# Kernel optimization log

Hardware: AMD Instinct MI355X
Metric: run time of the kernel (lower is better)

## Reference

```python
"""Hybrid decoder layer: macaron half-step SwiGLU FFN -> parallel head groups
(sliding-window GQA with attention sinks + ALiBi | stick-breaking attention)
sharing one combined input projection and one output projection -> second
half-step SwiGLU FFN -> final RMSNorm.

Input  x: (BATCH, SEQ, D_MODEL) float32
Output y: (BATCH, SEQ, D_MODEL) float32
"""
import jax, jax.numpy as jnp
from jax import lax

D_MODEL = 2048
BATCH = 16
SEQ = 2048
DEPTH = 1

HEAD_DIM = 64
N_SWA_HEADS = 16
N_SWA_KV = 4
N_SB_HEADS = 16
WINDOW = 128
BLOCK = 128
D_FF = 5504
EPS = 1e-6

SWA_Q = N_SWA_HEADS * HEAD_DIM
SWA_KV = N_SWA_KV * HEAD_DIM
SB_W = N_SB_HEADS * HEAD_DIM
MIX_W = SWA_Q + SB_W
IN_W = SWA_Q + 2 * SWA_KV + 3 * SB_W


def rmsnorm(x, g):
    xf = x.astype(jnp.float32)
    y = xf * lax.rsqrt(jnp.mean(xf * xf, axis=-1, keepdims=True) + EPS)
    return (y * g.astype(jnp.float32)).astype(x.dtype)


def swiglu(h, w_gate, w_up, w_down):
    return (jax.nn.silu(h @ w_gate) * (h @ w_up)) @ w_down


def alibi_slopes(n_heads):
    i = jnp.arange(1, n_heads + 1, dtype=jnp.float32)
    return jnp.exp2(-8.0 * i / n_heads)


def swa_sink_attention(q, k, v, sinks):
    """q: (B,S,H,D), k,v: (B,S,Hkv,D), sinks: (H,). Banded blocks: each 128-query
    block reads its own key block and the previous one."""
    B, S, H, D = q.shape
    Hkv = k.shape[2]
    G = H // Hkv
    nb = S // BLOCK
    qb = q.reshape(B, nb, BLOCK, Hkv, G, D)
    kb = k.reshape(B, nb, BLOCK, Hkv, D)
    vb = v.reshape(B, nb, BLOCK, Hkv, D)
    pad = ((0, 0), (1, 0), (0, 0), (0, 0), (0, 0))
    kk = jnp.concatenate([jnp.pad(kb[:, :-1], pad), kb], axis=2)
    vv = jnp.concatenate([jnp.pad(vb[:, :-1], pad), vb], axis=2)
    s = jnp.einsum('bnqhgd,bnkhd->bnhgqk', qb, kk).astype(jnp.float32) * (D ** -0.5)
    q_pos = jnp.arange(BLOCK)[:, None] + BLOCK
    k_pos = jnp.arange(2 * BLOCK)[None, :]
    dist = q_pos - k_pos
    valid = (dist >= 0) & (dist < WINDOW)
    blk = jnp.arange(nb)[:, None, None]
    valid = valid[None] & ((blk > 0) | (k_pos[None] >= BLOCK))
    slopes = alibi_slopes(H).reshape(Hkv, G)
    s = s - slopes[:, :, None, None] * dist.astype(jnp.float32)
    s = jnp.where(valid[None, :, None, None], s, -jnp.inf)
    sink = jnp.broadcast_to(sinks.astype(jnp.float32).reshape(1, 1, Hkv, G, 1, 1),
                            s.shape[:-1] + (1,))
    p = jax.nn.softmax(jnp.concatenate([s, sink], axis=-1), axis=-1)[..., :-1]
    o = jnp.einsum('bnhgqk,bnkhd->bnqhgd', p.astype(v.dtype), vv)
    return o.reshape(B, S, H * D)


def stick_breaking_attention(q, k, v):
    """q,k,v: (B,S,H,D). A[t,s] = sigmoid(z_ts) * prod_{s<j<t} (1 - sigmoid(z_tj)),
    strictly causal, swept over 128-query blocks against all keys."""
    B, S, H, D = q.shape
    nb = S // BLOCK
    qb = q.reshape(B, nb, BLOCK, H, D).transpose(1, 0, 2, 3, 4)
    k_pos = jnp.arange(S)

    def one_block(args):
        q_blk, n = args
        z = jnp.einsum('bqhd,bkhd->bhqk', q_blk, k).astype(jnp.float32) * (D ** -0.5)
        q_pos = n * BLOCK + jnp.arange(BLOCK)
        mask = k_pos[None, :] < q_pos[:, None]
        log_beta = jax.nn.log_sigmoid(z)
        log_1m = jnp.where(mask, jax.nn.log_sigmoid(-z), 0.0)
        after = lax.cumsum(log_1m, axis=3, reverse=True) - log_1m
        a = jnp.where(mask, jnp.exp(log_beta + after), 0.0)
        return jnp.einsum('bhqk,bkhd->bqhd', a.astype(v.dtype), v)

    o = lax.map(one_block, (qb, jnp.arange(nb)))
    return o.transpose(1, 0, 2, 3, 4).reshape(B, S, H * D)


def setup_inputs(seed: int = 0) -> dict:
    key = jax.random.key(seed)
    ks = jax.random.split(key, 16)
    L = DEPTH

    def w(k, shape, fan_in):
        return jax.random.normal(k, shape, jnp.float32) * (fan_in ** -0.5)

    def gain(k, shape):
        return 1.0 + 0.02 * jax.random.normal(k, shape, jnp.float32)

    return {
        "x": jax.random.normal(ks[0], (BATCH, SEQ, D_MODEL), jnp.float32),
        "ffn1_norm": gain(ks[1], (L, D_MODEL)),
        "ffn1_w_gate": w(ks[2], (L, D_MODEL, D_FF), D_MODEL),
        "ffn1_w_up": w(ks[3], (L, D_MODEL, D_FF), D_MODEL),
        "ffn1_w_down": w(ks[4], (L, D_FF, D_MODEL), D_FF),
        "mix_norm": gain(ks[5], (L, D_MODEL)),
        "w_in": w(ks[6], (L, D_MODEL, IN_W), D_MODEL),
        "swa_sinks": jax.random.normal(ks[7], (L, N_SWA_HEADS), jnp.float32),
        "swa_out_norm": gain(ks[8], (L, SWA_Q)),
        "sb_out_norm": gain(ks[9], (L, SB_W)),
        "w_out": w(ks[10], (L, MIX_W, D_MODEL), MIX_W),
        "ffn2_norm": gain(ks[11], (L, D_MODEL)),
        "ffn2_w_gate": w(ks[12], (L, D_MODEL, D_FF), D_MODEL),
        "ffn2_w_up": w(ks[13], (L, D_MODEL, D_FF), D_MODEL),
        "ffn2_w_down": w(ks[14], (L, D_FF, D_MODEL), D_FF),
        "final_norm": gain(ks[15], (D_MODEL,)),
    }


def reference(x, ffn1_norm, ffn1_w_gate, ffn1_w_up, ffn1_w_down, mix_norm, w_in,
              swa_sinks, swa_out_norm, sb_out_norm, w_out, ffn2_norm, ffn2_w_gate,
              ffn2_w_up, ffn2_w_down, final_norm):
    B, S, _ = x.shape
    for l in range(DEPTH):
        x = x + 0.5 * swiglu(rmsnorm(x, ffn1_norm[l]), ffn1_w_gate[l], ffn1_w_up[l], ffn1_w_down[l])

        h = rmsnorm(x, mix_norm[l])
        proj = h @ w_in[l]
        o1 = SWA_Q
        o2 = o1 + SWA_KV
        o3 = o2 + SWA_KV
        o4 = o3 + SB_W
        o5 = o4 + SB_W
        qa = proj[..., :o1].reshape(B, S, N_SWA_HEADS, HEAD_DIM)
        ka = proj[..., o1:o2].reshape(B, S, N_SWA_KV, HEAD_DIM)
        va = proj[..., o2:o3].reshape(B, S, N_SWA_KV, HEAD_DIM)
        qb = proj[..., o3:o4].reshape(B, S, N_SB_HEADS, HEAD_DIM)
        kb = proj[..., o4:o5].reshape(B, S, N_SB_HEADS, HEAD_DIM)
        vb = proj[..., o5:].reshape(B, S, N_SB_HEADS, HEAD_DIM)

        ya = swa_sink_attention(qa, ka, va, swa_sinks[l])
        yb = stick_breaking_attention(qb, kb, vb)

        y = jnp.concatenate([rmsnorm(ya, swa_out_norm[l]), rmsnorm(yb, sb_out_norm[l])], axis=-1)
        x = x + y @ w_out[l]

        x = x + 0.5 * swiglu(rmsnorm(x, ffn2_norm[l]), ffn2_w_gate[l], ffn2_w_up[l], ffn2_w_down[l])
    return rmsnorm(x, final_norm)
```

## Files before the change

### kernel.hip

```cpp
#include <hip/hip_runtime.h>
#include <hip/hip_cooperative_groups.h>
#include <cstdio>
#include <cstdint>
#include <type_traits>
namespace cg = cooperative_groups;
namespace pg8 {
#define PG8_LAS __attribute__((address_space(3)))
typedef unsigned short bf16_t;
typedef short bf16x8 __attribute__((ext_vector_type(8)));
typedef float f32x4 __attribute__((ext_vector_type(4)));
typedef unsigned u32x4 __attribute__((ext_vector_type(4)));
typedef int i32x4 __attribute__((ext_vector_type(4)));
typedef int i32x8 __attribute__((ext_vector_type(8)));
constexpr int BM = 256, BK = 64, HALF = 128, HTB = HALF * BK * 2  , STAGE_BYTES = 8 * HTB, NXCD = 8, WGM = 8;

__host__ __device__ __forceinline__ int lds_byte(int r, int c) { const int st = (r >> 4) * 2 + (c >> 5), rr = r & 15, cc = c & 31, ob = rr * 64 + cc * 2; return st * 1024 + (ob ^ (((ob >> 9) & 1) << 5)); }
__host__ __device__ __forceinline__ void stage_rc(int b, int& R, int& C) { const int st = b / 1024, sb = b % 1024, swz = sb ^ (((sb >> 9) & 1) << 5); R = (st >> 1) * 16 + swz / 64; C = (st & 1) * 32 + (swz % 64) / 2; }
__host__ __device__ __forceinline__ int perm32(int rho) { const int n = rho >> 4, i = rho & 15; return 8 * (i >> 2) + 4 * n + (i & 3); }

struct Unit { int pm, pn, ty; };
__host__ __device__ __forceinline__ int invperm32(int s) { return 16 * ((s >> 2) & 1) + 4 * (s >> 3) + (s & 3); }
struct Gemm { const bf16_t* A; const bf16_t* Bt; int M, N, K, ld, blk; };

struct StaticOrder {
    int nM, nN, nwg, G, c, rev;
    __host__ __device__ void init(int M, int N, int G_, int c_, int rev_ = 0) { nM = M / BM; nN = N / BM; nwg = nM * nN; G = G_; c = c_; rev = rev_; }
    __host__ __device__ bool next(int i, Unit& u) const {
        const long L = (long)i * G + c; if (L >= nwg) return false;
        u.ty = 0; map((int)L, u); return true;
    }
    __host__ __device__ void map(int L, Unit& u) const {
        int wgid = L; { const int q = nwg / NXCD, r = nwg % NXCD, xcd = wgid % NXCD, off = wgid / NXCD; wgid = (xcd < r ? xcd * (q + 1) : r * (q + 1) + (xcd - r) * q) + off; }
        const int nig = WGM * nN, gid = wgid / nig, fm = gid * WGM, gsz = (nM - fm) < WGM ? (nM - fm) : WGM;
        u.pm = fm + ((wgid % nig) % gsz); u.pn = (wgid % nig) / gsz; if (rev) u.pm = nM - 1 - u.pm;
    }
    __device__ __forceinline__ const char* pa(const Gemm& g, const Unit& u, size_t tstep) const { return (const char*)g.A + (size_t)u.pm * tstep; }
    __device__ __forceinline__ const char* pb(const Gemm& g, const Unit& u, size_t tstep) const { return (const char*)g.Bt + (size_t)u.pn * tstep; }
    __device__ __forceinline__ void a_ready(const Unit&) const {}
    __device__ __forceinline__ void done(const Unit&) const {}
};

__device__ __forceinline__ unsigned cvt_pk_bf16(float lo, float hi) { unsigned r; asm volatile("v_cvt_pk_bf16_f32 %0, %1, %2" : "=v"(r) : "v"(lo), "v"(hi)); return r; }
typedef float f32x2 __attribute__((ext_vector_type(2)));
typedef unsigned u32x2 __attribute__((ext_vector_type(2)));
typedef float f32x2 __attribute__((ext_vector_type(2)));
__device__ __forceinline__ unsigned pk4_fp8(float a, float b, float c, float d) {
    a = fminf(fmaxf(a, -448.f), 448.f); b = fminf(fmaxf(b, -448.f), 448.f); c = fminf(fmaxf(c, -448.f), 448.f); d = fminf(fmaxf(d, -448.f), 448.f);
    unsigned w = 0; w = __builtin_amdgcn_cvt_pk_fp8_f32(a, b, w, false); w = __builtin_amdgcn_cvt_pk_fp8_f32(c, d, w, true); return w; }
__device__ __forceinline__ float silu_mul(float g, float u) { return g * __builtin_amdgcn_rcpf(1.0f + __builtin_amdgcn_exp2f(-1.4426950408889634f * g)) * u; }

struct EpiSwiglu {
    static constexpr bool PERM = true, AFTER_DRAIN = false, MIDHOOK = false;
    bf16_t* O; int ldc; const float* ssq; float oscale; int nt_blk;
    __device__ __forceinline__ void operator()(const f32x4 (&acc)[2][2][4][2], const Unit& u, int wr, int wc, int fr, int fq) const {
        const int row0 = u.pm * BM + wr * 64 + fr, col0 = u.pn * HALF + wc * 32 + 8 * fq;
#pragma unroll
        for (int ai = 0; ai < 2; ++ai)
#pragma unroll
            for (int m = 0; m < 4; ++m) {
                bf16_t* rowp = nt_blk ? O + (((size_t)u.pm * nt_blk + (col0 >> 6)) * 2 + ai) * (HALF * BK) + (lds_byte(wr * 64 + fr + m * 16, col0 & 63) >> 1)
                                      : O + (size_t)(row0 + ai * HALF + m * 16) * ldc + col0;
                const float rs = (ssq ? rsqrtf(ssq[row0 + ai * HALF + m * 16] * (1.f / 2048.f) + 1e-6f) : 1.f) * oscale;
                const float nrl = -1.4426950408889634f * rs, rs2 = rs * rs;
                u32x4 w;
#pragma unroll
                for (int n = 0; n < 2; ++n)
// ... 97 lines not shown
};

template <bool MID, bool BASE16, bool F32OUT, bool W16, bool W8> struct EpiResidStat {
    static constexpr bool PERM = true, AFTER_DRAIN = false, MIDHOOK = MID;
    const void* base; float* out; bf16_t* xb16; unsigned char* xb8; float* ssq; float scale; const float* ssqy;
    __device__ __forceinline__ void mid(f32x4 (&acc)[2][2][4][2], const Unit& u, int wr, int wc, int fr, int fq) const {
#pragma unroll
        for (int ai = 0; ai < 2; ++ai)
#pragma unroll
            for (int m = 0; m < 4; ++m) { const int r = u.pm * BM + ai * HALF + wr * 64 + m * 16 + fr; const f32x2 sy = *(const f32x2*)(ssqy + 2 * r);
                const float ratio = rsqrtf(sy.x * (1.f / 1024.f) + 1e-6f) * sqrtf(sy.y * (1.f / 1024.f) + 1e-6f);
#pragma unroll
                for (int bj = 0; bj < 2; ++bj)
#pragma unroll
                    for (int n = 0; n < 2; ++n) acc[ai][bj][m][n] *= ratio; }
    }
    __device__ __forceinline__ void operator()(const f32x4 (&acc)[2][2][4][2], const Unit& u, int wr, int wc, int fr, int fq) const {
        const int col0 = u.pn * BM + wc * 32 + 8 * fq;
#pragma unroll
        for (int ai = 0; ai < 2; ++ai) {
            u32x4 b16[4][2]; f32x4 b32[4][2][2]; float sy[4];
#pragma unroll
            for (int m = 0; m < 4; ++m) { const int r = u.pm * BM + ai * HALF + wr * 64 + m * 16 + fr; const size_t off = (size_t)r * 2048 + col0;
                if (MID) sy[m] = ssqy[2 * r + 1];
#pragma unroll
                for (int bj = 0; bj < 2; ++bj) { const size_t o = off + bj * HALF;
                    if constexpr (BASE16) b16[m][bj] = *(const u32x4*)((const bf16_t*)base + o);
                    else { b32[m][bj][0] = *(const f32x4*)((const float*)base + o); b32[m][bj][1] = *(const f32x4*)((const float*)base + o + 4); } } }
#pragma unroll
            for (int m = 0; m < 4; ++m) { const int r = u.pm * BM + ai * HALF + wr * 64 + m * 16 + fr; const size_t off = (size_t)r * 2048 + col0;
                float sc = scale; if (MID) sc *= rsqrtf(sy[m] * (1.f / 1024.f) + 1e-6f);
                float s = 0.f;
#pragma unroll
                for (int bj = 0; bj < 2; ++bj) { const size_t o = off + bj * HALF;
                    f32x4 bs0, bs1;
                    if constexpr (BASE16) { const u32x4 bw = b16[m][bj];
                        bs0 = (f32x4){__uint_as_float(bw.x << 16), __uint_as_float(bw.x & 0xffff0000u), __uint_as_float(bw.y << 16), __uint_as_float(bw.y & 0xffff0000u)};
                        bs1 = (f32x4){__uint_as_float(bw.z << 16), __uint_as_float(bw.z & 0xffff0000u), __uint_as_float(bw.w << 16), __uint_as_float(bw.w & 0xffff0000u)}; }
                    else { bs0 = b32[m][bj][0]; bs1 = b32[m][bj][1]; }
                    const f32x4 v0 = bs0 + acc[ai][bj][m][0] * sc, v1 = bs1 + acc[ai][bj][m][1] * sc;
                    if constexpr (F32OUT) { *(f32x4*)(out + o) = v0; *(f32x4*)(out + o + 4) = v1; }
                    s += ((v0[0] * v0[0] + v0[1] * v0[1]) + (v0[2] * v0[2] + v0[3] * v0[3])) + ((v1[0] * v1[0] + v1[1] * v1[1]) + (v1[2] * v1[2] + v1[3] * v1[3]));
                    if constexpr (W16) { u32x4 w; w.x = cvt_pk_bf16(v0[0], v0[1]); w.y = cvt_pk_bf16(v0[2], v0[3]); w.z = cvt_pk_bf16(v1[0], v1[1]); w.w = cvt_pk_bf16(v1[2], v1[3]); *(u32x4*)(xb16 + o) = w; }
                    if constexpr (W8) { u32x2 w; w.x = pk4_fp8(v0[0], v0[1], v0[2], v0[3]); w.y = pk4_fp8(v1[0], v1[1], v1[2], v1[3]); *(u32x2*)(xb8 + o) = w; } }
                s += __shfl_xor(s, 16); s += __shfl_xor(s, 32);
                if (fq == 0) __hip_atomic_fetch_add(ssq + r, s, __ATOMIC_RELAXED, __HIP_MEMORY_SCOPE_AGENT); }
            asm volatile("" ::: "memory");
        }
    }
};
template <bool F> struct Frags { bf16x8 At[4][2], B0[2][2], B1[2][2]; };
template <> struct Frags<true> { i32x8 At[4], B0[2], B1[2]; };
template <class Epi, class Sched, bool ALIGN_EPI = false, bool SP2 = false, bool FP8 = false>
__device__ __forceinline__ void gemm_phase(PG8_LAS unsigned char* lds, const Gemm g, const Sched& S, const Epi& E) {
    int tid_ = threadIdx.x; asm volatile("" : "+v"(tid_));
    const int tid = tid_, wid = __builtin_amdgcn_readfirstlane(tid >> 6), lane = tid & 63, wr = wid >> 2, wc = wid & 3, fr = lane & 15, fq = lane >> 4;
    const int K = g.K, nt = K / BK, LD = g.blk ? BK : g.ld;
    unsigned voffA[2], voffB[2];
#pragma unroll
    for (int i = 0; i < 2; ++i) { int R, C; stage_rc(tid * 16 + i * 8192, R, C); const int Rb = Epi::PERM ? ((R & ~31) + perm32(R & 31)) : R;
        voffA[i] = (unsigned)(R * LD + C) * 2u; voffB[i] = (unsigned)(Rb * LD + C) * 2u;
        if (g.blk == 2) { voffA[i] = (unsigned)(tid * 16 + i * 8192); voffB[i] = voffA[i]; } }
    const size_t kstep = g.blk ? (size_t)BM * BK * 2 : (size_t)(BK * 2);
    const size_t hstep = (size_t)HALF * LD * 2;
    const size_t tstep = g.blk ? (size_t)nt * BM * BK * 2 : 2 * hstep;
    const unsigned ldsw = (unsigned)wid * 1024u;
    const int aoff = lds_byte(wr * 64 + fr, fq * 8), boff = lds_byte(wc * 32 + fr, fq * 8);
#define PG8_SA(b, h) (((b) * 2 + (h)) * HTB)
#define PG8_SB(b, h) ((4 + (b) * 2 + (h)) * HTB)
#define PG8_STAGE(bufoff, gbase, voff) do { _Pragma("unroll") for (int _i = 0; _i < 2; ++_i) \
        __builtin_amdgcn_global_load_lds((const unsigned*)((const char*)(gbase) + (voff)[_i]), (PG8_LAS unsigned*)(lds + (bufoff) + ldsw + _i * 8192), 16, 0, 0); } while (0)
#define PG8_LDA(dst, b, h) do { if constexpr (FP8) { _Pragma("unroll") for (int m = 0; m < 4; ++m) dst[m] = __builtin_shufflevector(*(const PG8_LAS i32x4*)(lds + PG8_SA(b, h) + aoff + m * 2048), *(const PG8_LAS i32x4*)(lds + PG8_SA(b, h) + aoff + m * 2048 + 1024), 0, 1, 2, 3, 4, 5, 6, 7); } \
    else { _Pragma("unroll") for (int m = 0; m < 4; ++m) _Pragma("unroll") for (int k = 0; k < 2; ++k) dst[m][k] = *(const PG8_LAS bf16x8*)(lds + PG8_SA(b, h) + aoff + m * 2048 + k * 1024); } } while (0)
#define PG8_LDB(dst, b, h) do { if constexpr (FP8) { _Pragma("unroll") for (int n = 0; n < 2; ++n) dst[n] = __builtin_shufflevector(*(const PG8_LAS i32x4*)(lds + PG8_SB(b, h) + boff + n * 2048), *(const PG8_LAS i32x4*)(lds + PG8_SB(b, h) + boff + n * 2048 + 1024), 0, 1, 2, 3, 4, 5, 6, 7); } \
    else { _Pragma("unroll") for (int n = 0; n < 2; ++n) _Pragma("unroll") for (int k = 0; k < 2; ++k) dst[n][k] = *(const PG8_LAS bf16x8*)(lds + PG8_SB(b, h) + boff + n * 2048 + k * 1024); } } while (0)
#define PG8_CAT(x) __builtin_shufflevector(__builtin_bit_cast(i32x4, (x)[0]), __builtin_bit_cast(i32x4, (x)[1]), 0, 1, 2, 3, 4, 5, 6, 7)
#define PG8_MMA(ai, bj, At, Bt) do { __builtin_amdgcn_s_setprio(1); if constexpr (FP8) { _Pragma("unroll") for (int m = 0; m < 4; ++m) _Pragma("unroll") for (int n = 0; n < 2; ++n) \
        asm volatile("v_mfma_f32_16x16x128_f8f6f4 %0, %1, %2, %0" : "+v"(acc[ai][bj][m][n]) : "v"(Bt[n]), "v"(At[m])); } else { \
        _Pragma("unroll") for (int m = 0; m < 4; ++m) _Pragma("unroll") for (int n = 0; n < 2; ++n) _Pragma("unroll") for (int k = 0; k < 2; ++k) \
        acc[ai][bj][m][n] = __builtin_amdgcn_mfma_f32_16x16x32_bf16(Bt[n][k], At[m][k], acc[ai][bj][m][n], 0, 0, 0); } __builtin_amdgcn_s_setprio(0); } while (0)
#define PG8_WAIT_V(n) asm volatile("s_waitcnt vmcnt(" #n ")" ::: "memory")
#define PG8_WAIT_L(n) asm volatile("s_waitcnt lgkmcnt(" #n ")" ::: "memory")
#define PG8_BAR __builtin_amdgcn_s_barrier()
#define PG8_SCHED __builtin_amdgcn_sched_barrier(0)
    Unit cur, nxt; int ui = 0;
    if (!S.next(0, cur)) return;
    f32x4 acc[2][2][4][2];
#pragma unroll
    for (int a = 0; a < 2; ++a)
#pragma unroll
        for (int b = 0; b < 2; ++b)
#pragma unroll
            for (int m = 0; m < 4; ++m)
#pragma unroll
                for (int n = 0; n < 2; ++n) acc[a][b][m][n] = (f32x4){0.f, 0.f, 0.f, 0.f};
    Frags<FP8> frg_; auto& At = frg_.At; auto& B0 = frg_.B0; auto& B1 = frg_.B1;
    const char* cA = S.pa(g, cur, tstep); const char* cB = S.pb(g, cur, tstep);
    S.a_ready(cur);
    if constexpr (SP2) {
        PG8_STAGE(PG8_SB(0, 0), cB, voffB); PG8_STAGE(PG8_SB(0, 1), cB + hstep, voffB); PG8_STAGE(PG8_SA(0, 0), cA, voffA); PG8_STAGE(PG8_SA(0, 1), cA + hstep, voffA);
        if (wr == 1) PG8_BAR;
        PG8_WAIT_V(2); PG8_BAR;
        PG8_STAGE(PG8_SB(1, 0), cB + kstep, voffB); PG8_STAGE(PG8_SA(1, 0), cA + kstep, voffA); PG8_STAGE(PG8_SB(1, 1), cB + hstep + kstep, voffB);
        PG8_WAIT_V(6); PG8_BAR;
    } else {
        PG8_STAGE(PG8_SB(0, 0), cB, voffB); PG8_STAGE(PG8_SA(0, 0), cA, voffA); PG8_STAGE(PG8_SB(0, 1), cB + hstep, voffB); PG8_STAGE(PG8_SA(0, 1), cA + hstep, voffA);
        if (wr == 1) PG8_BAR;
        PG8_WAIT_V(4); PG8_BAR;
        PG8_STAGE(PG8_SB(1, 0), cB + kstep, voffB); PG8_STAGE(PG8_SA(1, 0), cA + kstep, voffA); PG8_STAGE(PG8_SB(1, 1), cB + hstep + kstep, voffB);
// ... 231 lines not shown
    for (int d0 = 0; d0 < 4; ++d0) { p0 = MFMA32(kf[d0], qr[d0], p0); p1 = MFMA32(kf[4 + d0], qr[d0], p1); }
#pragma unroll
    for (int r = 0; r < 16; ++r) { z[r] = p0[r]; z[16 + r] = p1[r]; }
}
template <int BLK> __device__ __forceinline__ void sb_block(f32x16 (&o)[2], float& carry, const f32x16& p, const bf16x8 (&vf)[8], int a, bool diag, int qpos, int hi) {
    float u[16], be[16];
#pragma unroll
    for (int i = 0; i < 16; ++i) { const float e = __builtin_amdgcn_exp2f(fminf(p[i], 126.f)); const float uu = __builtin_amdgcn_rcpf(1.0f + e); u[i] = uu; be[i] = e * uu; }
    if (diag) {
#pragma unroll
        for (int i = 0; i < 16; ++i) { const int key = 64 * a + 32 * BLK + crow(i, hi); if (key >= qpos) { u[i] = 1.f; be[i] = 0.f; } }
    }
    float X[16], T[4], oth[4], PS[4], SS[4];
#pragma unroll
    for (int k = 0; k < 4; ++k) { const float x2 = u[4 * k + 3], x1 = x2 * u[4 * k + 2], x0 = x1 * u[4 * k + 1]; X[4 * k + 3] = 1.f; X[4 * k + 2] = x2; X[4 * k + 1] = x1; X[4 * k] = x0; T[k] = x0 * u[4 * k]; }
#pragma unroll
    for (int k = 0; k < 4; ++k) { oth[k] = __shfl_xor(T[k], 32); PS[k] = T[k] * oth[k]; }
    SS[3] = carry;
#pragma unroll
    for (int k = 2; k >= 0; --k) SS[k] = SS[k + 1] * PS[k + 1];
    carry = SS[0] * PS[0];
    float A[16];
#pragma unroll
    for (int k = 0; k < 4; ++k) { const float R = hi ? SS[k] : SS[k] * oth[k];
        A[4 * k + 3] = be[4 * k + 3] * R; A[4 * k + 2] = be[4 * k + 2] * (X[4 * k + 2] * R); A[4 * k + 1] = be[4 * k + 1] * (X[4 * k + 1] * R); A[4 * k] = be[4 * k] * (X[4 * k] * R); }
#pragma unroll
    for (int j = 0; j < 2; ++j) { u32x4 w; w.x = pk2(A[8 * j], A[8 * j + 1]); w.y = pk2(A[8 * j + 2], A[8 * j + 3]); w.z = pk2(A[8 * j + 4], A[8 * j + 5]); w.w = pk2(A[8 * j + 6], A[8 * j + 7]);
        const bf16x8 pa = __builtin_bit_cast(bf16x8, w); o[0] = MFMA32(pa, vf[(2 * BLK + j) * 2], o[0]); o[1] = MFMA32(pa, vf[(2 * BLK + j) * 2 + 1], o[1]); }
}
__device__ __forceinline__ void sb_tile(f32x16 (&o)[2], float& carry, const bf16x8 (&kf)[8], const bf16x8 (&vf)[8], const bf16x8 (&qr)[4], int a, bool diag, int qpos, int hi) {
    f32x16 p0 = {}, p1 = {};
#pragma unroll
    for (int d0 = 0; d0 < 4; ++d0) { p1 = MFMA32(kf[4 + d0], qr[d0], p1); p0 = MFMA32(kf[d0], qr[d0], p0); }
    sb_block<1>(o, carry, p1, vf, a, diag, qpos, hi);
    sb_block<0>(o, carry, p0, vf, a, diag, qpos, hi);
}
__device__ __forceinline__ void store_o(const f32x16 (&o)[2], bf16_t* Yp  , float* ssqp  , LAS unsigned char* stg, int lane) {
    const int dl = lane & 31, hi = lane >> 5;
    LAS bf16_t* st = (LAS bf16_t*)stg;
#pragma unroll
    for (int d0 = 0; d0 < 2; ++d0)
#pragma unroll
        for (int r = 0; r < 16; ++r) { const unsigned w = pk2(o[d0][r], 0.f); st[crow(r, hi) * 64 + d0 * 32 + dl] = (bf16_t)(w & 0xffffu); }
    asm volatile("s_waitcnt lgkmcnt(0)" ::: "memory");
#pragma unroll
    for (int i = 0; i < 4; ++i) { const int row = i * 8 + (lane >> 3), ch = lane & 7; const u32x4 v = *(const LAS u32x4*)(st + row * 64 + ch * 8); *(u32x4*)(Yp + (size_t)row * 2048 + ch * 8) = v;
        float s = 0.f;
#pragma unroll
        for (int e = 0; e < 4; ++e) { const float a = bf_lo(v[e]), b = bf_hi(v[e]); s += a * a + b * b; }
        s += __shfl_xor(s, 1); s += __shfl_xor(s, 2); s += __shfl_xor(s, 4);
        if (ch == 0) __hip_atomic_fetch_add(ssqp + 2 * row, s, __ATOMIC_RELAXED, __HIP_MEMORY_SCOPE_AGENT); }
    asm volatile("s_waitcnt lgkmcnt(0)" ::: "memory");
}
__device__ __forceinline__ void sb_item(int b, int h, int c, const bf16_t* __restrict__ Q, const bf16_t* __restrict__ KF, const bf16_t* __restrict__ VF, bf16_t* Y, float* ssqy, LAS unsigned char* stg, int lane) {
    const int r32 = lane & 31, hi = lane >> 5, q0 = 32 * c, qpos = q0 + r32;
    const bf16_t* Qrow = Q + (size_t)(b * SEQ + qpos) * 2048 + 1024 + h * 64;
    bf16x8 qr[4];
#pragma unroll
    for (int d0 = 0; d0 < 4; ++d0) qr[d0] = *(const bf16x8*)(Qrow + d0 * 16 + hi * 8);
    const bf16_t* Kb = KF + (size_t)(b * NKVH + 4 + h) * 131072; const bf16_t* Vb = VF + (size_t)(b * NKVH + 4 + h) * 131072;
    f32x16 o[2]; o[0] = f32x16{}; o[1] = f32x16{};
    float carry = 1.f;
    bool diag = true;
    bf16x8 kc[8], kn[8], vf[8];
    int a = c >> 1;
    load_k(kc, Kb, a, lane);
#pragma unroll 1
    for (;;) {
        load_v(vf, Vb, a, lane);
        load_k(kn, Kb, a > 0 ? a - 1 : 0, lane);
        sb_tile(o, carry, kc, vf, qr, a, diag, qpos, hi); diag = false;
        if (a == 0) break;
        if (__all(carry < 1.17549435e-38f)) break;
        --a;
#pragma unroll
        for (int i = 0; i < 8; ++i) kc[i] = kn[i];
    }
    store_o(o, Y + (size_t)(b * SEQ + q0) * 2048 + 1024 + h * 64, ssqy + (size_t)(b * SEQ + q0) * 2 + 1, stg, lane);
}
__device__ __forceinline__ void swa_item(int b, int h, int c, const bf16_t* __restrict__ Q, const bf16_t* __restrict__ KF, const bf16_t* __restrict__ VF, bf16_t* Y, float* ssqy, float sink2, float slope2, LAS unsigned char* stg, int lane) {
    const int r32 = lane & 31, hi = lane >> 5, q0 = 32 * c, qpos = q0 + r32, kv = h >> 2;
    const bf16_t* Qrow = Q + (size_t)(b * SEQ + qpos) * 2048 + h * 64;
    bf16x8 qr[4];
#pragma unroll
    for (int d0 = 0; d0 < 4; ++d0) qr[d0] = *(const bf16x8*)(Qrow + d0 * 16 + hi * 8);
    const bf16_t* Kb = KF + (size_t)(b * NKVH + kv) * 131072; const bf16_t* Vb = VF + (size_t)(b * NKVH + kv) * 131072;
    f32x16 o[2]; o[0] = f32x16{}; o[1] = f32x16{};
    float m = sink2, l = hi ? 0.f : 1.f;
    const int ah = c >> 1;
    bf16x8 kc[8], kn[8], vf[8];
    int a = (ah >= 2 ? ah - 2 : 0);
    load_k(kc, Kb, a, lane);
#pragma unroll 1
    for (;;) {
        load_v(vf, Vb, a, lane);
        load_k(kn, Kb, a < ah ? a + 1 : ah, lane);
        float z[32]; qk_tile(z, kc, qr);
        const float dbase = (float)(qpos - 64 * a - 4 * hi);
        float rm = -INFINITY;
#pragma unroll
        for (int i = 0; i < 32; ++i) { const float dist = dbase - (float)(32 * (i >> 4) + ((i & 15) & 3) + 8 * ((i & 15) >> 2));
            float s = z[i] - slope2 * dist; s = (dist >= 0.f && dist < 128.f) ? s : -INFINITY; z[i] = s; rm = fmaxf(rm, s); }
        rm = fmaxf(rm, __shfl_xor(rm, 32));
        const float mn = fmaxf(m, rm), f = __builtin_amdgcn_exp2f(m - mn); m = mn;
        float A[32]; float ls = 0.f;
#pragma unroll
        for (int i = 0; i < 32; ++i) { A[i] = __builtin_amdgcn_exp2f(z[i] - mn); ls += A[i]; }
        l = l * f + ls;
#pragma unroll
        for (int r = 0; r < 16; ++r) { const float fr_ = __shfl(f, crow(r, hi)); o[0][r] *= fr_; o[1][r] *= fr_; }
        pv_acc(o, A, vf);
        if (a == ah) break;
        ++a;
#pragma unroll
        for (int i = 0; i < 8; ++i) kc[i] = kn[i];
    }
    l += __shfl_xor(l, 32);
    const float inv = 1.0f / l;
#pragma unroll
    for (int r = 0; r < 16; ++r) { const float ir = __shfl(inv, crow(r, hi)); o[0][r] *= ir; o[1][r] *= ir; }
    store_o(o, Y + (size_t)(b * SEQ + q0) * 2048 + h * 64, ssqy + (size_t)(b * SEQ + q0) * 2, stg, lane);
}

#define XB_TMO      128
#define XB_XCNT(j)  (256  + 64 * (j))
#define XB_XSUB(j)  (1280 + 64 * (j))
#define XB_XGEN(j)  (2304 + 64 * (j))
#define XB_TOP      3328
#define XB_TOPGEN   3392
#define XCD_BAR_WORDS 3456
#define XB_SPIN_CAP (1u << 18)

__device__ __forceinline__ unsigned xb_ld(unsigned* p)              { return __hip_atomic_load(p, __ATOMIC_RELAXED, __HIP_MEMORY_SCOPE_AGENT); }
__device__ __forceinline__ unsigned xb_add(unsigned* p, unsigned v) { return __hip_atomic_fetch_add(p, v, __ATOMIC_RELAXED, __HIP_MEMORY_SCOPE_AGENT); }
__device__ __forceinline__ unsigned xb_xcc_id() { return (unsigned)__builtin_amdgcn_s_getreg((3 << 11) | 20) & 0xFu; }
#define XB_SPIN(cond, bar) do { unsigned _sp = 0; while (cond) { __builtin_amdgcn_s_sleep(1); \
    if ((++_sp & 255u) == 0u) { if (xb_ld(&(bar)[XB_TMO])) break; if (_sp > XB_SPIN_CAP) { atomicAdd(&(bar)[XB_TMO], 1u); break; } } } } while (0)

struct XcdBarrier {
    unsigned* bar; unsigned x;
    volatile LAS unsigned* st;
};

__device__ __forceinline__ XcdBarrier xcd_barrier_post(unsigned* bar, volatile LAS unsigned* st) {
    XcdBarrier b; b.bar = bar; b.x = xb_xcc_id(); b.st = st;
    if (threadIdx.x == 0) (void)xb_add(&bar[XB_XCNT(b.x)], 1u);
    return b;
}
__device__ __forceinline__ void xcd_barrier_complete(unsigned* bar, unsigned x, unsigned& nloc, unsigned& nx) {
    const unsigned G = gridDim.x * gridDim.y * gridDim.z;
    unsigned sum, cnt, mine, sp = 0u;
    for (;;) {
        sum = 0u; cnt = 0u; mine = 0u;
#pragma unroll
        for (unsigned j = 0; j < 16; ++j) { const unsigned c = xb_ld(&bar[XB_XCNT(j)]); sum += c; cnt += (c > 0u) ? 1u : 0u; mine = (j == x) ? c : mine; }
        if (sum == G) break;
        __builtin_amdgcn_s_sleep(1);
        if ((++sp & 255u) == 0u) { if (xb_ld(&bar[XB_TMO])) break; if (sp > XB_SPIN_CAP) { atomicAdd(&bar[XB_TMO], 1u); break; } }
    }
    nloc = mine > 0u ? mine : 1u; nx = cnt > 0u ? cnt : 1u;
}

__device__ __forceinline__ void xcd_barrier(const XcdBarrier& b) {
    asm volatile("s_waitcnt vmcnt(0)" ::: "memory");
    __syncthreads();
    if (threadIdx.x == 0) {
        unsigned* bar = b.bar;
        __builtin_amdgcn_s_waitcnt(0);
        unsigned nloc = b.st[0], nx = b.st[1];
        if (nloc == 0u) { xcd_barrier_complete(bar, b.x, nloc, nx); b.st[0] = nloc; b.st[1] = nx; }
        const unsigned old = xb_add(&bar[XB_XSUB(b.x)], 1u);
        const unsigned gen = old / nloc;
        if (old + 1u == (gen + 1u) * nloc) {
            __builtin_amdgcn_fence(__ATOMIC_RELEASE, "agent");
            asm volatile("s_waitcnt vmcnt(0)" ::: "memory");
            const unsigned og = xb_add(&bar[XB_TOP], 1u);
            const unsigned tg = og / nx;
            if (og + 1u == (tg + 1u) * nx) xb_add(&bar[XB_TOPGEN], 1u);
            else XB_SPIN(xb_ld(&bar[XB_TOPGEN]) == tg, bar);
            __builtin_amdgcn_fence(__ATOMIC_ACQUIRE, "agent");
            xb_add(&bar[XB_XGEN(b.x)], 1u);
            asm volatile("s_waitcnt vmcnt(0)" ::: "memory");
        } else {
            XB_SPIN(xb_ld(&bar[XB_XGEN(b.x)]) == gen, bar);
            __builtin_amdgcn_fence(__ATOMIC_ACQUIRE, "agent");
            asm volatile("s_waitcnt vmcnt(0)" ::: "memory");
        }
    }
    __syncthreads();
}

struct Args { const float* in[16]; float* out; unsigned char* ws; };
__global__ void __launch_bounds__(NWAVES * 64, 2) hybrid_fwd(Args args) {
    extern __shared__ __attribute__((aligned(16))) unsigned char lds_raw[];
    LAS unsigned char* lds = (LAS unsigned char*)lds_raw;
    cg::grid_group grid = cg::this_grid();
    volatile LAS unsigned* bst = (volatile LAS unsigned*)(lds + LDS_STAGE);
    if (threadIdx.x < 2) bst[threadIdx.x] = 0u;
    __syncthreads();
    const XcdBarrier xbar = xcd_barrier_post((unsigned*)(args.ws + WS_CTL), bst);
    const int tid = threadIdx.x, lane = tid & 63, wave = __builtin_amdgcn_readfirstlane(tid >> 6);
    const int G = gridDim.x, gw = blockIdx.x * NWAVES + wave, NGW = G * NWAVES;
    unsigned char* ws = args.ws;
    const float* x = args.in[0];
    float* out = args.out;
    bf16_t* WGU1 = (bf16_t*)(ws + WS_WGU1); bf16_t* WD1 = (bf16_t*)(ws + WS_WD1); bf16_t* WIN = (bf16_t*)(ws + WS_WIN); bf16_t* WOUT = (bf16_t*)(ws + WS_WOUT);
    bf16_t* WGU2 = (bf16_t*)(ws + WS_WGU2); bf16_t* WD2 = (bf16_t*)(ws + WS_WD2);
    bf16_t* HN = (bf16_t*)(ws + WS_HN); bf16_t* HB = (bf16_t*)(ws + WS_H); bf16_t* QB = (bf16_t*)(ws + WS_Q); bf16_t* KF = (bf16_t*)(ws + WS_KF); bf16_t* VF = (bf16_t*)(ws + WS_VF);
    bf16_t* YB = (bf16_t*)(ws + WS_Y);
    float* ssq1 = (float*)(ws + WS_SSQ); float* ssq2 = ssq1 + MTOK; float* ssqy = ssq2 + MTOK; float* ssq3 = ssqy + 2 * MTOK;
    unsigned char* X2F8 = ws + WS_X2F8; bf16_t* X2B = (bf16_t*)(ws + WS_X2B);

    {
        constexpr int I_GU = 43 * 32, I_DN = 16 * 86, I_IN = 36 * 32, I_OUT = 16 * 32;
        constexpr int NITEMS = 4 * I_GU + 2 * I_DN + I_IN + I_OUT;
        for (int it = gw; it < NITEMS; it += NGW) {
            int r = it;
            if (r < I_GU) { transpose_item(args.in[2], DM, DFF, WGU1, 1, r, lane); continue; } r -= I_GU;
            if (r < I_GU) { transpose_item(args.in[3], DM, DFF, WGU1, 2, r, lane); continue; } r -= I_GU;
            if (r < I_DN) { transpose_item(args.in[4], DFF, DM, WD1, 0, r, lane, nullptr, nullptr, 0, DFF / 64); continue; } r -= I_DN;
            if (r < I_IN) { transpose_item(args.in[6], DM, 4608, WIN, 3, r, lane, args.in[5]); continue; } r -= I_IN;
            if (r < I_OUT) { transpose_item(args.in[10], DM, DM, WOUT, 0, r, lane, args.in[8], args.in[9]); continue; } r -= I_OUT;
            if (r < I_GU) { transpose_item<true>(args.in[12], DM, DFF, WGU2, 1, r, lane, args.in[11]); continue; } r -= I_GU;
            if (r < I_GU) { transpose_item<true>(args.in[13], DM, DFF, WGU2, 2, r, lane, args.in[11]); continue; } r -= I_GU;
            transpose_item(args.in[14], DFF, DM, WD2, 0, r, lane, nullptr, nullptr, 0, DFF / 64);
        }
        for (int m = gw; m < MTOK; m += NGW) rms_row_bf16(x + (size_t)m * DM, args.in[1], HN + (size_t)m * DM, lane);
        for (int i = blockIdx.x * (NWAVES * 64) + tid; i < 5 * MTOK; i += G * NWAVES * 64) ssq1[i] = 0.f;
    }
    grid.sync();
    {
        pg8::Gemm g{HN, WGU1, MTOK, 2 * DFF, DM, DM, 0}; pg8::StaticOrder S; S.init(MTOK, 2 * DFF, G, (int)blockIdx.x);
        pg8::EpiSwiglu E{HB, LDH, nullptr, 1.0f, DFF / 64};
        pg8::gemm_phase<pg8::EpiSwiglu, pg8::StaticOrder, true, true>(lds, g, S, E);
    }
    xcd_barrier(xbar);
    {
        pg8::Gemm g{HB, WD1, MTOK, DM, DFF, LDH, 2}; pg8::StaticOrder S; S.init(MTOK, DM, G, (int)blockIdx.x, 1);
        pg8::EpiResidStat<false, false, false, true, false> E{x, nullptr, HN, nullptr, ssq1, 0.5f, nullptr};
        pg8::gemm_phase<pg8::EpiResidStat<false, false, false, true, false>, pg8::StaticOrder, false, true>(lds, g, S, E);
    }
    xcd_barrier(xbar);
    {
        pg8::Gemm g{HN, WIN, MTOK, NQK, DM, DM, 0}; pg8::InProjOrder S; S.init(MTOK, NQK, NVT, G, (int)blockIdx.x, HN, WIN, DM);
        pg8::EpiInProj E{pg8::EpiQK{QB, KF, QSCALE, ssq1}, pg8::EpiVT{VF, ssq1}};
        pg8::gemm_phase<pg8::EpiInProj, pg8::InProjOrder, true, true>(lds, g, S, E);
    }
    xcd_barrier(xbar);
    for (int pi = gw; pi < NBATCH * 16 * 8; pi += NGW) {
        const int bh = pi >> 3, s = pi & 7, b = bh >> 4, h = bh & 15;
#pragma unroll 1
        for (int i = 0; i < 8; ++i) { const int c = 16 * (i >> 1) + ((i & 1) ? 15 - s : s); sb_item(b, h, c, QB, KF, VF, YB, ssqy, lds + wave * 4096, lane); }
        const float sink2 = args.in[7][h] * LOG2E, slope2 = __builtin_amdgcn_exp2f(-0.5f * (float)(h + 1)) * LOG2E;
#pragma unroll 1
        for (int i = 0; i < 8; ++i) { const int c = 16 * (i >> 1) + ((i & 1) ? 15 - s : s); swa_item(b, h, c, QB, KF, VF, YB, ssqy, sink2, slope2, lds + wave * 4096, lane); }
    }
    xcd_barrier(xbar);
    {
        pg8::Gemm g{YB, WOUT, MTOK, DM, DM, DM, 0}; pg8::StaticOrder S; S.init(MTOK, DM, G, (int)blockIdx.x);
        pg8::EpiResidStat<true, true, false, true, true> E{HN, nullptr, X2B, X2F8, ssq2, 1.0f, ssqy};
        pg8::gemm_phase<pg8::EpiResidStat<true, true, false, true, true>, pg8::StaticOrder, false, true>(lds, g, S, E);
    }
    xcd_barrier(xbar);
    {
        pg8::Gemm g{(const bf16_t*)X2F8, WGU2, MTOK, 2 * DFF, DM / 2, DM / 2, 0}; pg8::StaticOrder S; S.init(MTOK, 2 * DFF, G, (int)blockIdx.x);
        pg8::EpiSwiglu E{HB, LDH, ssq2, 1.0f / W8_SCALE, DFF / 64};
        pg8::gemm_phase<pg8::EpiSwiglu, pg8::StaticOrder, true, true, true>(lds, g, S, E);
    }
    xcd_barrier(xbar);
    {
        pg8::Gemm g{HB, WD2, MTOK, DM, DFF, LDH, 2}; pg8::StaticOrder S; S.init(MTOK, DM, G, (int)blockIdx.x, 1);
        pg8::EpiResidStat<false, true, false, true, false> E{X2B, nullptr, HN, nullptr, ssq3, 0.5f, nullptr};
        pg8::gemm_phase<pg8::EpiResidStat<false, true, false, true, false>, pg8::StaticOrder, false, true>(lds, g, S, E);
    }
    xcd_barrier(xbar);
    for (int m = gw; m < MTOK; m += NGW) final_row(HN + (size_t)m * DM, ssq3[m], args.in[15], out + (size_t)m * DM, lane);
}

extern "C" void kernel_launch(void* const* d_in, const int* in_sizes, int n_in, void* d_out, int out_size, void* d_ws, size_t ws_size, hipStream_t stream) {
    static int grid_blocks = 0;
    if (grid_blocks == 0) {
        if (n_in != 16 || in_sizes[0] != MTOK * DM || out_size != MTOK * DM || ws_size < WS_END) {
            fprintf(stderr, "kernel_launch: unexpected shapes (n_in %d in0 %d out %d ws %zu)\n", n_in, n_in > 0 ? in_sizes[0] : -1, out_size, ws_size); grid_blocks = -1; return; }
        int dev = 0, cus = 0, per_cu = 0;
        hipGetDevice(&dev);
        hipDeviceGetAttribute(&cus, hipDeviceAttributeMultiprocessorCount, dev);
        hipFuncSetAttribute((const void*)hybrid_fwd, hipFuncAttributeMaxDynamicSharedMemorySize, LDS_BYTES);
        hipOccupancyMaxActiveBlocksPerMultiprocessor(&per_cu, (const void*)hybrid_fwd, NWAVES * 64, LDS_BYTES);
        if (per_cu < 1) { fprintf(stderr, "kernel_launch: occupancy query says %d blocks/CU\n", per_cu); per_cu = 1; }
        grid_blocks = cus * per_cu;
    }
    if (grid_blocks < 0) return;
    if (hipMemsetAsync((char*)d_ws + WS_CTL, 0, CTL_BYTES, stream) != hipSuccess) { fprintf(stderr, "kernel_launch: hipMemsetAsync failed\n"); return; }
    Args a{};
    for (int i = 0; i < 16; ++i) a.in[i] = (const float*)d_in[i];
    a.out = (float*)d_out; a.ws = (unsigned char*)d_ws;
    void* kargs[] = {&a};
    hipError_t e = hipLaunchCooperativeKernel((const void*)hybrid_fwd, dim3(grid_blocks), dim3(NWAVES * 64), kargs, LDS_BYTES, stream);
    if (e != hipSuccess) fprintf(stderr, "cooperative launch failed: %s (grid %d)\n", hipGetErrorString(e), grid_blocks);
}
```

Before: 4.347 ms.

## Shrink attention tiles to 32 keys, skip idle rescales, recompute lane ids

Sliding-window and stick-breaking attention now walk 32-key blocks instead of 64-key ones, double-buffering both K and V fragments. The sliding-window loop applies masks only on edge blocks and rescales the output only when the running max grows. Lane and thread ids are recomputed with mbcnt instead of held in registers, which aims to cut register pressure and raise occupancy. Several residual GEMMs also switch to the aligned epilogue. Risks are more loop iterations, more global loads per key, and changed numerical ordering.

```diff
diff --git a/kernel.hip b/kernel.hip
--- a/kernel.hip
+++ b/kernel.hip
@@ -12,6 +12,7 @@
 typedef unsigned u32x4 __attribute__((ext_vector_type(4)));
 typedef int i32x4 __attribute__((ext_vector_type(4)));
 typedef int i32x8 __attribute__((ext_vector_type(8)));
+__device__ __forceinline__ int lane_id() { int l; asm volatile("v_mbcnt_lo_u32_b32 %0, -1, 0\n\tv_mbcnt_hi_u32_b32 %0, -1, %0" : "=v"(l)); return l; }
 constexpr int BM = 256, BK = 64, HALF = 128, HTB = HALF * BK * 2  , STAGE_BYTES = 8 * HTB, NXCD = 8, WGM = 8;
 
 __host__ __device__ __forceinline__ int lds_byte(int r, int c) { const int st = (r >> 4) * 2 + (c >> 5), rr = r & 15, cc = c & 31, ob = rr * 64 + cc * 2; return st * 1024 + (ob ^ (((ob >> 9) & 1) << 5)); }
@@ -215,9 +216,9 @@
 template <bool F> struct Frags { bf16x8 At[4][2], B0[2][2], B1[2][2]; };
 template <> struct Frags<true> { i32x8 At[4], B0[2], B1[2]; };
 template <class Epi, class Sched, bool ALIGN_EPI = false, bool SP2 = false, bool FP8 = false>
-__device__ __forceinline__ void gemm_phase(PG8_LAS unsigned char* lds, const Gemm g, const Sched& S, const Epi& E) {
-    int tid_ = threadIdx.x; asm volatile("" : "+v"(tid_));
-    const int tid = tid_, wid = __builtin_amdgcn_readfirstlane(tid >> 6), lane = tid & 63, wr = wid >> 2, wc = wid & 3, fr = lane & 15, fq = lane >> 4;
+__device__ __forceinline__ void gemm_phase(PG8_LAS unsigned char* lds, const Gemm g, const Sched& S, const Epi& E, const int wave_s  ) {
+    const int tid_ = wave_s * 64 + lane_id();
+    const int tid = tid_, wid = wave_s, lane = tid & 63, wr = wid >> 2, wc = wid & 3, fr = lane & 15, fq = lane >> 4;
     const int K = g.K, nt = K / BK, LD = g.blk ? BK : g.ld;
     unsigned voffA[2], voffB[2];
 #pragma unroll
@@ -555,6 +556,21 @@
         if (ch == 0) __hip_atomic_fetch_add(ssqp + 2 * row, s, __ATOMIC_RELAXED, __HIP_MEMORY_SCOPE_AGENT); }
     asm volatile("s_waitcnt lgkmcnt(0)" ::: "memory");
 }
+__device__ __forceinline__ void load_kb(bf16x8 (&kf)[4], const bf16_t* __restrict__ Kb, int kb, int lane) {
+#pragma unroll
+    for (int d0 = 0; d0 < 4; ++d0) kf[d0] = *(const bf16x8*)(Kb + (size_t)kb * 2048 + d0 * 512 + lane * 8);
+}
+__device__ __forceinline__ void load_vb(bf16x8 (&vf)[4], const bf16_t* __restrict__ Vb, int kb, int lane) {
+#pragma unroll
+    for (int j = 0; j < 2; ++j)
+#pragma unroll
+        for (int d0 = 0; d0 < 2; ++d0) vf[j * 2 + d0] = *(const bf16x8*)(Vb + (size_t)((2 * kb + j) * 2 + d0) * 512 + lane * 8);
+}
+__device__ __forceinline__ void pv_block(f32x16 (&o)[2], const f32x16& p, const bf16x8 (&vf)[4]) {
+#pragma unroll
+    for (int j = 0; j < 2; ++j) { u32x4 w; w.x = pk2(p[8 * j], p[8 * j + 1]); w.y = pk2(p[8 * j + 2], p[8 * j + 3]); w.z = pk2(p[8 * j + 4], p[8 * j + 5]); w.w = pk2(p[8 * j + 6], p[8 * j + 7]);
+        const bf16x8 pa = __builtin_bit_cast(bf16x8, w); o[0] = MFMA32(pa, vf[j * 2], o[0]); o[1] = MFMA32(pa, vf[j * 2 + 1], o[1]); }
+}
 __device__ __forceinline__ void sb_item(int b, int h, int c, const bf16_t* __restrict__ Q, const bf16_t* __restrict__ KF, const bf16_t* __restrict__ VF, bf16_t* Y, float* ssqy, LAS unsigned char* stg, int lane) {
     const int r32 = lane & 31, hi = lane >> 5, q0 = 32 * c, qpos = q0 + r32;
     const bf16_t* Qrow = Q + (size_t)(b * SEQ + qpos) * 2048 + 1024 + h * 64;
@@ -564,20 +580,41 @@
     const bf16_t* Kb = KF + (size_t)(b * NKVH + 4 + h) * 131072; const bf16_t* Vb = VF + (size_t)(b * NKVH + 4 + h) * 131072;
     f32x16 o[2]; o[0] = f32x16{}; o[1] = f32x16{};
     float carry = 1.f;
-    bool diag = true;
-    bf16x8 kc[8], kn[8], vf[8];
-    int a = c >> 1;
-    load_k(kc, Kb, a, lane);
+    bf16x8 kc[4], kn[4], vc[4], vn[4];
+    int kb = c;
+    load_kb(kc, Kb, kb, lane); load_vb(vc, Vb, kb, lane);
 #pragma unroll 1
     for (;;) {
-        load_v(vf, Vb, a, lane);
-        load_k(kn, Kb, a > 0 ? a - 1 : 0, lane);
-        sb_tile(o, carry, kc, vf, qr, a, diag, qpos, hi); diag = false;
-        if (a == 0) break;
+        const int kp = kb > 0 ? kb - 1 : 0;
+        load_kb(kn, Kb, kp, lane); load_vb(vn, Vb, kp, lane);
+        f32x16 p = {};
+#pragma unroll
+        for (int d0 = 0; d0 < 4; ++d0) p = MFMA32(kc[d0], qr[d0], p);
+        float u[16], be[16];
+#pragma unroll
+        for (int i = 0; i < 16; ++i) { const float e = __builtin_amdgcn_exp2f(fminf(p[i], 126.f)); const float uu = __builtin_amdgcn_rcpf(1.0f + e); u[i] = uu; be[i] = e * uu; }
+        if (kb == c) {
+#pragma unroll
+            for (int i = 0; i < 16; ++i) { if (crow(i, hi) >= r32) { u[i] = 1.f; be[i] = 0.f; } }
+        }
+        float X[16], T[4], oth[4], PS[4], SS[4];
+#pragma unroll
+        for (int k = 0; k < 4; ++k) { const float x2 = u[4 * k + 3], x1 = x2 * u[4 * k + 2], x0 = x1 * u[4 * k + 1]; X[4 * k + 3] = 1.f; X[4 * k + 2] = x2; X[4 * k + 1] = x1; X[4 * k] = x0; T[k] = x0 * u[4 * k]; }
+#pragma unroll
+        for (int k = 0; k < 4; ++k) { oth[k] = __shfl_xor(T[k], 32); PS[k] = T[k] * oth[k]; }
+        SS[3] = carry;
+#pragma unroll
+        for (int k = 2; k >= 0; --k) SS[k] = SS[k + 1] * PS[k + 1];
+        carry = SS[0] * PS[0];
+#pragma unroll
+        for (int k = 0; k < 4; ++k) { const float R = hi ? SS[k] : SS[k] * oth[k];
+            p[4 * k + 3] = be[4 * k + 3] * R; p[4 * k + 2] = be[4 * k + 2] * (X[4 * k + 2] * R); p[4 * k + 1] = be[4 * k + 1] * (X[4 * k + 1] * R); p[4 * k] = be[4 * k] * (X[4 * k] * R); }
+        pv_block(o, p, vc);
+        if (kb == 0) break;
         if (__all(carry < 1.17549435e-38f)) break;
-        --a;
-#pragma unroll
-        for (int i = 0; i < 8; ++i) kc[i] = kn[i];
+        --kb;
+#pragma unroll
+        for (int i = 0; i < 4; ++i) { kc[i] = kn[i]; vc[i] = vn[i]; }
     }
     store_o(o, Y + (size_t)(b * SEQ + q0) * 2048 + 1024 + h * 64, ssqy + (size_t)(b * SEQ + q0) * 2 + 1, stg, lane);
 }
@@ -590,33 +627,47 @@
     const bf16_t* Kb = KF + (size_t)(b * NKVH + kv) * 131072; const bf16_t* Vb = VF + (size_t)(b * NKVH + kv) * 131072;
     f32x16 o[2]; o[0] = f32x16{}; o[1] = f32x16{};
     float m = sink2, l = hi ? 0.f : 1.f;
-    const int ah = c >> 1;
-    bf16x8 kc[8], kn[8], vf[8];
-    int a = (ah >= 2 ? ah - 2 : 0);
-    load_k(kc, Kb, a, lane);
+    const int klo = c >= 4 ? c - 4 : 0;
+    bf16x8 kc[4], kn[4], vc[4], vn[4];
+    int kb = c;
+    load_kb(kc, Kb, kb, lane); load_vb(vc, Vb, kb, lane);
 #pragma unroll 1
     for (;;) {
-        load_v(vf, Vb, a, lane);
-        load_k(kn, Kb, a < ah ? a + 1 : ah, lane);
-        float z[32]; qk_tile(z, kc, qr);
-        const float dbase = (float)(qpos - 64 * a - 4 * hi);
-        float rm = -INFINITY;
-#pragma unroll
-        for (int i = 0; i < 32; ++i) { const float dist = dbase - (float)(32 * (i >> 4) + ((i & 15) & 3) + 8 * ((i & 15) >> 2));
-            float s = z[i] - slope2 * dist; s = (dist >= 0.f && dist < 128.f) ? s : -INFINITY; z[i] = s; rm = fmaxf(rm, s); }
+        const int kp = kb > klo ? kb - 1 : klo;
+        load_kb(kn, Kb, kp, lane); load_vb(vn, Vb, kp, lane);
+        f32x16 p = {};
+#pragma unroll
+        for (int d0 = 0; d0 < 4; ++d0) p = MFMA32(kc[d0], qr[d0], p);
+        const float dbase = (float)(qpos - 32 * kb - 4 * hi), sbase = slope2 * dbase;
+#pragma unroll
+        for (int r = 0; r < 16; ++r) p[r] = __builtin_fmaf(slope2, (float)((r & 3) + 8 * (r >> 2)), p[r]) - sbase;
+        if (kb == c) {
+#pragma unroll
+            for (int r = 0; r < 16; ++r) p[r] = ((float)((r & 3) + 8 * (r >> 2)) <= dbase) ? p[r] : -INFINITY;
+        } else if (kb + 4 == c) {
+            const float dlim = dbase - 128.f;
+#pragma unroll
+            for (int r = 0; r < 16; ++r) p[r] = ((float)((r & 3) + 8 * (r >> 2)) > dlim) ? p[r] : -INFINITY;
+        }
+        float r0 = fmaxf(p[0], p[1]), r1 = fmaxf(p[2], p[3]);
+#pragma unroll
+        for (int r = 4; r < 16; r += 4) { r0 = fmaxf(r0, fmaxf(p[r], p[r + 1])); r1 = fmaxf(r1, fmaxf(p[r + 2], p[r + 3])); }
+        float rm = fmaxf(r0, r1);
         rm = fmaxf(rm, __shfl_xor(rm, 32));
-        const float mn = fmaxf(m, rm), f = __builtin_amdgcn_exp2f(m - mn); m = mn;
-        float A[32]; float ls = 0.f;
-#pragma unroll
-        for (int i = 0; i < 32; ++i) { A[i] = __builtin_amdgcn_exp2f(z[i] - mn); ls += A[i]; }
-        l = l * f + ls;
-#pragma unroll
-        for (int r = 0; r < 16; ++r) { const float fr_ = __shfl(f, crow(r, hi)); o[0][r] *= fr_; o[1][r] *= fr_; }
-        pv_acc(o, A, vf);
-        if (a == ah) break;
-        ++a;
-#pragma unroll
-        for (int i = 0; i < 8; ++i) kc[i] = kn[i];
+        if (__any(rm > m)) {
+            const float mn = fmaxf(m, rm), f = __builtin_amdgcn_exp2f(m - mn); m = mn; l *= f;
+#pragma unroll
+            for (int r = 0; r < 16; ++r) { const float fr_ = __shfl(f, crow(r, hi)); o[0][r] *= fr_; o[1][r] *= fr_; }
+        }
+        float l0 = 0.f, l1 = 0.f;
+#pragma unroll
+        for (int r = 0; r < 16; r += 2) { p[r] = __builtin_amdgcn_exp2f(p[r] - m); p[r + 1] = __builtin_amdgcn_exp2f(p[r + 1] - m); l0 += p[r]; l1 += p[r + 1]; }
+        l += l0 + l1;
+        pv_block(o, p, vc);
+        if (kb == klo) break;
+        --kb;
+#pragma unroll
+        for (int i = 0; i < 4; ++i) { kc[i] = kn[i]; vc[i] = vn[i]; }
     }
     l += __shfl_xor(l, 32);
     const float inv = 1.0f / l;
@@ -645,9 +696,9 @@
     volatile LAS unsigned* st;
 };
 
-__device__ __forceinline__ XcdBarrier xcd_barrier_post(unsigned* bar, volatile LAS unsigned* st) {
+__device__ __forceinline__ XcdBarrier xcd_barrier_post(unsigned* bar, volatile LAS unsigned* st, const bool t0  ) {
     XcdBarrier b; b.bar = bar; b.x = xb_xcc_id(); b.st = st;
-    if (threadIdx.x == 0) (void)xb_add(&bar[XB_XCNT(b.x)], 1u);
+    if (t0) (void)xb_add(&bar[XB_XCNT(b.x)], 1u);
     return b;
 }
 __device__ __forceinline__ void xcd_barrier_complete(unsigned* bar, unsigned x, unsigned& nloc, unsigned& nx) {
@@ -664,10 +715,10 @@
     nloc = mine > 0u ? mine : 1u; nx = cnt > 0u ? cnt : 1u;
 }
 
-__device__ __forceinline__ void xcd_barrier(const XcdBarrier& b) {
+__device__ __forceinline__ void xcd_barrier(const XcdBarrier& b, const bool t0  ) {
     asm volatile("s_waitcnt vmcnt(0)" ::: "memory");
     __syncthreads();
-    if (threadIdx.x == 0) {
+    if (t0) {
         unsigned* bar = b.bar;
         __builtin_amdgcn_s_waitcnt(0);
         unsigned nloc = b.st[0], nx = b.st[1];
@@ -693,16 +744,18 @@
     __syncthreads();
 }
 
+__device__ __forceinline__ int fresh_lane() { return pg8::lane_id(); }
 struct Args { const float* in[16]; float* out; unsigned char* ws; };
 __global__ void __launch_bounds__(NWAVES * 64, 2) hybrid_fwd(Args args) {
     extern __shared__ __attribute__((aligned(16))) unsigned char lds_raw[];
     LAS unsigned char* lds = (LAS unsigned char*)lds_raw;
     cg::grid_group grid = cg::this_grid();
+    const int wave = __builtin_amdgcn_readfirstlane((int)threadIdx.x >> 6);
+#define T0() (wave == 0 && pg8::lane_id() == 0)
     volatile LAS unsigned* bst = (volatile LAS unsigned*)(lds + LDS_STAGE);
-    if (threadIdx.x < 2) bst[threadIdx.x] = 0u;
+    if (wave == 0) { const int l_ = pg8::lane_id(); if (l_ < 2) bst[l_] = 0u; }
     __syncthreads();
-    const XcdBarrier xbar = xcd_barrier_post((unsigned*)(args.ws + WS_CTL), bst);
-    const int tid = threadIdx.x, lane = tid & 63, wave = __builtin_amdgcn_readfirstlane(tid >> 6);
+    const XcdBarrier xbar = xcd_barrier_post((unsigned*)(args.ws + WS_CTL), bst, T0());
     const int G = gridDim.x, gw = blockIdx.x * NWAVES + wave, NGW = G * NWAVES;
     unsigned char* ws = args.ws;
     const float* x = args.in[0];
@@ -715,6 +768,7 @@
     unsigned char* X2F8 = ws + WS_X2F8; bf16_t* X2B = (bf16_t*)(ws + WS_X2B);
 
     {
+        const int lane = pg8::lane_id(), tid = wave * 64 + lane;
         constexpr int I_GU = 43 * 32, I_DN = 16 * 86, I_IN = 36 * 32, I_OUT = 16 * 32;
         constexpr int NITEMS = 4 * I_GU + 2 * I_DN + I_IN + I_OUT;
         for (int it = gw; it < NITEMS; it += NGW) {
@@ -735,49 +789,52 @@
     {
         pg8::Gemm g{HN, WGU1, MTOK, 2 * DFF, DM, DM, 0}; pg8::StaticOrder S; S.init(MTOK, 2 * DFF, G, (int)blockIdx.x);
         pg8::EpiSwiglu E{HB, LDH, nullptr, 1.0f, DFF / 64};
-        pg8::gemm_phase<pg8::EpiSwiglu, pg8::StaticOrder, true, true>(lds, g, S, E);
-    }
-    xcd_barrier(xbar);
+        pg8::gemm_phase<pg8::EpiSwiglu, pg8::StaticOrder, true, true>(lds, g, S, E, wave);
+    }
+    xcd_barrier(xbar, T0());
     {
         pg8::Gemm g{HB, WD1, MTOK, DM, DFF, LDH, 2}; pg8::StaticOrder S; S.init(MTOK, DM, G, (int)blockIdx.x, 1);
         pg8::EpiResidStat<false, false, false, true, false> E{x, nullptr, HN, nullptr, ssq1, 0.5f, nullptr};
-        pg8::gemm_phase<pg8::EpiResidStat<false, false, false, true, false>, pg8::StaticOrder, false, true>(lds, g, S, E);
-    }
-    xcd_barrier(xbar);
+        pg8::gemm_phase<pg8::EpiResidStat<false, false, false, true, false>, pg8::StaticOrder, true, true>(lds, g, S, E, wave);
+    }
+    xcd_barrier(xbar, T0());
     {
         pg8::Gemm g{HN, WIN, MTOK, NQK, DM, DM, 0}; pg8::InProjOrder S; S.init(MTOK, NQK, NVT, G, (int)blockIdx.x, HN, WIN, DM);
         pg8::EpiInProj E{pg8::EpiQK{QB, KF, QSCALE, ssq1}, pg8::EpiVT{VF, ssq1}};
-        pg8::gemm_phase<pg8::EpiInProj, pg8::InProjOrder, true, true>(lds, g, S, E);
-    }
-    xcd_barrier(xbar);
+        pg8::gemm_phase<pg8::EpiInProj, pg8::InProjOrder, true, true>(lds, g, S, E, wave);
+    }
+    xcd_barrier(xbar, T0());
+    { const int lane5 = fresh_lane();
     for (int pi = gw; pi < NBATCH * 16 * 8; pi += NGW) {
         const int bh = pi >> 3, s = pi & 7, b = bh >> 4, h = bh & 15;
 #pragma unroll 1
-        for (int i = 0; i < 8; ++i) { const int c = 16 * (i >> 1) + ((i & 1) ? 15 - s : s); sb_item(b, h, c, QB, KF, VF, YB, ssqy, lds + wave * 4096, lane); }
+        for (int i = 0; i < 8; ++i) { const int c = 16 * (i >> 1) + ((i & 1) ? 15 - s : s); sb_item(b, h, c, QB, KF, VF, YB, ssqy, lds + wave * 4096, lane5); }
         const float sink2 = args.in[7][h] * LOG2E, slope2 = __builtin_amdgcn_exp2f(-0.5f * (float)(h + 1)) * LOG2E;
 #pragma unroll 1
-        for (int i = 0; i < 8; ++i) { const int c = 16 * (i >> 1) + ((i & 1) ? 15 - s : s); swa_item(b, h, c, QB, KF, VF, YB, ssqy, sink2, slope2, lds + wave * 4096, lane); }
-    }
-    xcd_barrier(xbar);
+        for (int i = 0; i < 8; ++i) { const int c = 16 * (i >> 1) + ((i & 1) ? 15 - s : s); swa_item(b, h, c, QB, KF, VF, YB, ssqy, sink2, slope2, lds + wave * 4096, lane5); }
+    }
+    }
+    xcd_barrier(xbar, T0());
     {
         pg8::Gemm g{YB, WOUT, MTOK, DM, DM, DM, 0}; pg8::StaticOrder S; S.init(MTOK, DM, G, (int)blockIdx.x);
         pg8::EpiResidStat<true, true, false, true, true> E{HN, nullptr, X2B, X2F8, ssq2, 1.0f, ssqy};
-        pg8::gemm_phase<pg8::EpiResidStat<true, true, false, true, true>, pg8::StaticOrder, false, true>(lds, g, S, E);
-    }
-    xcd_barrier(xbar);
+        pg8::gemm_phase<pg8::EpiResidStat<true, true, false, true, true>, pg8::StaticOrder, true, true>(lds, g, S, E, wave);
+    }
+    xcd_barrier(xbar, T0());
     {
         pg8::Gemm g{(const bf16_t*)X2F8, WGU2, MTOK, 2 * DFF, DM / 2, DM / 2, 0}; pg8::StaticOrder S; S.init(MTOK, 2 * DFF, G, (int)blockIdx.x);
         pg8::EpiSwiglu E{HB, LDH, ssq2, 1.0f / W8_SCALE, DFF / 64};
-        pg8::gemm_phase<pg8::EpiSwiglu, pg8::StaticOrder, true, true, true>(lds, g, S, E);
-    }
-    xcd_barrier(xbar);
+        pg8::gemm_phase<pg8::EpiSwiglu, pg8::StaticOrder, true, true, true>(lds, g, S, E, wave);
+    }
+    xcd_barrier(xbar, T0());
     {
         pg8::Gemm g{HB, WD2, MTOK, DM, DFF, LDH, 2}; pg8::StaticOrder S; S.init(MTOK, DM, G, (int)blockIdx.x, 1);
         pg8::EpiResidStat<false, true, false, true, false> E{X2B, nullptr, HN, nullptr, ssq3, 0.5f, nullptr};
-        pg8::gemm_phase<pg8::EpiResidStat<false, true, false, true, false>, pg8::StaticOrder, false, true>(lds, g, S, E);
-    }
-    xcd_barrier(xbar);
-    for (int m = gw; m < MTOK; m += NGW) final_row(HN + (size_t)m * DM, ssq3[m], args.in[15], out + (size_t)m * DM, lane);
+        pg8::gemm_phase<pg8::EpiResidStat<false, true, false, true, false>, pg8::StaticOrder, true, true>(lds, g, S, E, wave);
+    }
+    xcd_barrier(xbar, T0());
+    { const int lane11 = fresh_lane();
+    for (int m = gw; m < MTOK; m += NGW) final_row(HN + (size_t)m * DM, ssq3[m], args.in[15], out + (size_t)m * DM, lane11); }
 }
 
 extern "C" void kernel_launch(void* const* d_in, const int* in_sizes, int n_in, void* d_out, int out_size, void* d_ws, size_t ws_size, hipStream_t stream) {
```

Measured after the change: 4.321 ms. About the same (-0.6%).
